# Kernel optimization log

Measured on AMD Instinct MI355X. Metric: run time of the kernel, lower is better.

## Reference

```python
"""Two-layer hybrid decoder trunk with parallel head groups (Hymba-style).

Each layer runs one pre-RMSNorm mixer sub-layer. A single combined input
projection feeds two head groups that read the same normalised input:
  * GLA group  : 4 heads of gated linear attention (key dim 64, value dim 128),
                 low-rank data-dependent forget gate, chunked causal form.
  * RWKV group : 8 heads of RWKV-7 time mixing (head size 64) with data-dependent
                 decay and the generalised delta-rule vector-valued state update.
Each group's output is multiplied by a SiLU gate path of its width (taken from
the same input projection). The gated outputs are concatenated (512 + 512 =
1024 mixing width) and sent through one output projection, then a plain
residual add. A final RMSNorm closes the trunk.

Inputs:  x (BATCH, SEQ, D_MODEL) float32 plus per-layer parameters stacked on a
         leading DEPTH axis.
Output:  (BATCH, SEQ, D_MODEL).
"""
import jax, jax.numpy as jnp
from jax import lax
import numpy as np

D_MODEL = 1024
BATCH = 2
SEQ = 8192
DEPTH = 2

D_MIX = D_MODEL
NORM_EPS = 1e-6

GLA_HEADS = 4
GLA_DK = 64
GLA_DV = 128
GLA_KW = GLA_HEADS * GLA_DK
GLA_VW = GLA_HEADS * GLA_DV
GLA_GATE_RANK = 16
GLA_TAU = 16.0
GLA_CHUNK = 64

RWKV_HEAD = 64
RWKV_W = D_MIX - GLA_VW
RWKV_HEADS = RWKV_W // RWKV_HEAD
RWKV_DECAY_RANK = 64
RWKV_A_RANK = 64
RWKV_GN_EPS = 64e-5

GLA_SPLITS = (GLA_KW, GLA_KW, GLA_VW, GLA_GATE_RANK, GLA_VW)
RWKV_SHIFT_SPLITS = (RWKV_W, RWKV_W, RWKV_W, RWKV_DECAY_RANK, RWKV_A_RANK)
GLA_IN = sum(GLA_SPLITS)
RWKV_SHIFT_W = sum(RWKV_SHIFT_SPLITS)
RWKV_IN = RWKV_SHIFT_W + RWKV_W
IN_WIDTH = GLA_IN + RWKV_IN


def _split(t, sizes):
    idx = np.cumsum(np.array(sizes))[:-1].tolist()
    return jnp.split(t, idx, axis=-1)


def _rmsnorm(x, w):
    xf = x.astype(jnp.float32)
    y = xf * lax.rsqrt(jnp.mean(xf * xf, axis=-1, keepdims=True) + NORM_EPS)
    return (y * w.astype(jnp.float32)).astype(x.dtype)


def _gla_chunked(q, k, v, log_a):
    """Causal gated linear attention, chunked form.
    q, k, log_a: (B, T, H, DK) float32; v: (B, T, H, DV). Returns (B, T, H, DV).
    S_t = diag(a_t) S_{t-1} + k_t^T v_t ;  o_t = q_t S_t."""
    B, T, H, DK = q.shape
    DV = v.shape[-1]
    C = GLA_CHUNK
    N = T // C

    def to_chunks(t):
        return t.reshape(B, N, C, H, t.shape[-1]).transpose(1, 0, 3, 2, 4)

    qc, kc, vc, gc = to_chunks(q), to_chunks(k), to_chunks(v), to_chunks(log_a)
    b = jnp.cumsum(gc, axis=3)
    b_last = b[:, :, :, -1:, :]
    q_in = qc * jnp.exp(b)
    k_in = kc * jnp.exp(-b)
    k_st = kc * jnp.exp(b_last - b)
    causal = jnp.tril(jnp.ones((C, C), dtype=bool))
    scores = jnp.einsum('nbhid,nbhjd->nbhij', q_in, k_in)
    scores = jnp.where(causal, scores, 0.0)
    o_intra = jnp.einsum('nbhij,nbhjv->nbhiv', scores, vc)
    d_state = jnp.einsum('nbhjd,nbhjv->nbhdv', k_st, vc)
    chunk_decay = jnp.exp(b_last[:, :, :, 0, :])

    def step(S, inp):
        dS, dec = inp
        return S * dec[..., None] + dS, S

    S0 = jnp.zeros((B, H, DK, DV), jnp.float32)
    _, S_prev = lax.scan(step, S0, (d_state, chunk_decay))
    o_inter = jnp.einsum('nbhid,nbhdv->nbhiv', q_in, S_prev)
    o = o_intra + o_inter
    return o.transpose(1, 0, 3, 2, 4).reshape(B, T, H, DV)


def _rwkv7_scan(r, decay, k, v, kk, a):
    """RWKV-7 generalised delta rule. All inputs (B, T, H, N) float32.
    S_t = S_{t-1} (diag(w_t) - kk_t^T (a_t * kk_t)) + v_t^T k_t ;  y_t = S_t r_t.
    S is (value dim, key dim)."""
    B, T, H, N = r.shape

    def step(S, inp):
        r_t, w_t, k_t, v_t, kk_t, a_t = inp
        sa = jnp.einsum('bhvk,bhk->bhv', S, -kk_t)
        S = (S * w_t[:, :, None, :]
             + sa[..., None] * (kk_t * a_t)[:, :, None, :]
             + v_t[..., None] * k_t[:, :, None, :])
        y = jnp.einsum('bhvk,bhk->bhv', S, r_t)
        return S, y

    xs = tuple(t.transpose(1, 0, 2, 3) for t in (r, decay, k, v, kk, a))
    S0 = jnp.zeros((B, H, N, N), jnp.float32)
    _, y = lax.scan(step, S0, xs)
    return y.transpose(1, 0, 2, 3)


def _hybrid_layer(x, norm_w, w_in, gla_gate_up, gla_gate_bias, gla_norm_w,
                  rwkv_mu, rwkv_w0, rwkv_w_up, rwkv_a0, rwkv_a_up, rwkv_k_k,
                  rwkv_k_a, rwkv_r_k, rwkv_ln_w, rwkv_ln_b, w_out):
    B, T, _ = x.shape
    f32 = jnp.float32
    h = _rmsnorm(x, norm_w)
    u = (h @ w_in).astype(f32)
    gla_u, rwkv_u = u[..., :GLA_IN], u[..., GLA_IN:]

    gq, gk, gv, glr, gg = _split(gla_u, GLA_SPLITS)
    log_a = jax.nn.log_sigmoid(glr @ gla_gate_up.astype(f32) + gla_gate_bias.astype(f32)) / GLA_TAU
    q = gq.reshape(B, T, GLA_HEADS, GLA_DK) * (GLA_DK ** -0.5)
    k = gk.reshape(B, T, GLA_HEADS, GLA_DK)
    v = gv.reshape(B, T, GLA_HEADS, GLA_DV)
    o = _gla_chunked(q, k, v, log_a.reshape(B, T, GLA_HEADS, GLA_DK))
    o = o * lax.rsqrt(jnp.mean(o * o, axis=-1, keepdims=True) + NORM_EPS) * gla_norm_w.astype(f32)
    gla_out = o.reshape(B, T, GLA_VW) * jax.nn.silu(gg)

    shifted_cols = rwkv_u[..., :RWKV_SHIFT_W]
    rg = rwkv_u[..., RWKV_SHIFT_W:]
    prev = jnp.pad(shifted_cols, ((0, 0), (1, 0), (0, 0)))[:, :-1]
    mixed = shifted_cols + (prev - shifted_cols) * rwkv_mu.astype(f32)
    r, rk, rv, wl, al = _split(mixed, RWKV_SHIFT_SPLITS)
    w = -jax.nn.softplus(-(rwkv_w0.astype(f32) + jnp.tanh(wl) @ rwkv_w_up.astype(f32))) - 0.5
    decay = jnp.exp(-jnp.exp(w))
    a = jax.nn.sigmoid(rwkv_a0.astype(f32) + al @ rwkv_a_up.astype(f32))
    kk = (rk * rwkv_k_k.astype(f32)).reshape(B, T, RWKV_HEADS, RWKV_HEAD)
    kk = kk / jnp.maximum(jnp.linalg.norm(kk, axis=-1, keepdims=True), 1e-12)
    rk = rk * (1.0 + (a - 1.0) * rwkv_k_a.astype(f32))
    hs = (B, T, RWKV_HEADS, RWKV_HEAD)
    r_h, k_h, v_h = r.reshape(hs), rk.reshape(hs), rv.reshape(hs)
    y = _rwkv7_scan(r_h, decay.reshape(hs), k_h, v_h, kk, a.reshape(hs))
    mu = jnp.mean(y, axis=-1, keepdims=True)
    var = jnp.mean(jnp.square(y - mu), axis=-1, keepdims=True)
    y = ((y - mu) * lax.rsqrt(var + RWKV_GN_EPS)).reshape(B, T, RWKV_W)
    y = y * rwkv_ln_w.astype(f32) + rwkv_ln_b.astype(f32)
    bonus = jnp.sum(r_h * k_h * rwkv_r_k.astype(f32), axis=-1, keepdims=True) * v_h
    rwkv_out = (y + bonus.reshape(B, T, RWKV_W)) * jax.nn.silu(rg)

    merged = jnp.concatenate([gla_out, rwkv_out], axis=-1).astype(x.dtype)
    return x + merged @ w_out


def setup_inputs(seed: int = 0) -> dict:
    key = jax.random.key(seed)
    ks = jax.random.split(key, 20)
    n = jax.random.normal
    L = DEPTH
    return {
        "x": n(ks[0], (BATCH, SEQ, D_MODEL), jnp.float32),
        "norm_w": 1.0 + 0.05 * n(ks[1], (L, D_MODEL), jnp.float32),
        "w_in": n(ks[2], (L, D_MODEL, IN_WIDTH), jnp.float32) * D_MODEL ** -0.5,
        "gla_gate_up": n(ks[3], (L, GLA_GATE_RANK, GLA_KW), jnp.float32) * GLA_GATE_RANK ** -0.5,
        "gla_gate_bias": 0.1 * n(ks[4], (L, GLA_KW), jnp.float32),
        "gla_norm_w": 1.0 + 0.05 * n(ks[5], (L, GLA_DV), jnp.float32),
        "rwkv_mu": jax.random.uniform(ks[6], (L, RWKV_SHIFT_W), jnp.float32),
        "rwkv_w0": jax.random.uniform(ks[7], (L, RWKV_W), jnp.float32, -6.0, -1.0),
        "rwkv_w_up": 0.1 * n(ks[8], (L, RWKV_DECAY_RANK, RWKV_W), jnp.float32),
        "rwkv_a0": 0.1 * n(ks[9], (L, RWKV_W), jnp.float32),
        "rwkv_a_up": 0.1 * n(ks[10], (L, RWKV_A_RANK, RWKV_W), jnp.float32),
        "rwkv_k_k": 0.85 + 0.05 * n(ks[11], (L, RWKV_W), jnp.float32),
        "rwkv_k_a": 1.0 + 0.05 * n(ks[12], (L, RWKV_W), jnp.float32),
        "rwkv_r_k": 0.1 * n(ks[13], (L, RWKV_HEADS, RWKV_HEAD), jnp.float32),
        "rwkv_ln_w": 1.0 + 0.05 * n(ks[14], (L, RWKV_W), jnp.float32),
        "rwkv_ln_b": 0.02 * n(ks[15], (L, RWKV_W), jnp.float32),
        "w_out": n(ks[16], (L, D_MIX, D_MODEL), jnp.float32) * D_MIX ** -0.5,
        "final_norm_w": 1.0 + 0.05 * n(ks[17], (D_MODEL,), jnp.float32),
    }


def reference(x, norm_w, w_in, gla_gate_up, gla_gate_bias, gla_norm_w, rwkv_mu,
              rwkv_w0, rwkv_w_up, rwkv_a0, rwkv_a_up, rwkv_k_k, rwkv_k_a,
              rwkv_r_k, rwkv_ln_w, rwkv_ln_b, w_out, final_norm_w):
    for l in range(DEPTH):
        x = _hybrid_layer(x, norm_w[l], w_in[l], gla_gate_up[l], gla_gate_bias[l],
                          gla_norm_w[l], rwkv_mu[l], rwkv_w0[l], rwkv_w_up[l],
                          rwkv_a0[l], rwkv_a_up[l], rwkv_k_k[l], rwkv_k_a[l],
                          rwkv_r_k[l], rwkv_ln_w[l], rwkv_ln_b[l], w_out[l])
    return _rmsnorm(x, final_norm_w)
```

## Files before the change

### kernel.hip

```cpp
#include <hip/hip_runtime.h>
#include <hip/hip_cooperative_groups.h>
#include <cstdio>
#include <cstdint>
namespace cg = cooperative_groups;
namespace pg8 {
#define PG8_LAS __attribute__((address_space(3)))
typedef unsigned short bf16_t;
typedef short bf16x8 __attribute__((ext_vector_type(8)));
typedef float f32x4 __attribute__((ext_vector_type(4)));
typedef unsigned u32x4 __attribute__((ext_vector_type(4)));
constexpr int BM = 256, BK = 64, HALF = 128, HTB = HALF * BK * 2  , STAGE_BYTES = 8 * HTB, NXCD = 8, WGM = 8;

__host__ __device__ __forceinline__ int lds_byte(int r, int c) { const int st = (r >> 4) * 2 + (c >> 5), rr = r & 15, cc = c & 31, ob = rr * 64 + cc * 2; return st * 1024 + (ob ^ (((ob >> 9) & 1) << 5)); }
__host__ __device__ __forceinline__ void stage_rc(int b, int& R, int& C) { const int st = b / 1024, sb = b % 1024, swz = sb ^ (((sb >> 9) & 1) << 5); R = (st >> 1) * 16 + swz / 64; C = (st & 1) * 32 + (swz % 64) / 2; }
__host__ __device__ __forceinline__ int perm32(int rho) { const int n = rho >> 4, i = rho & 15; return 8 * (i >> 2) + 4 * n + (i & 3); }

struct Unit { int pm, pn; };
struct Gemm { const bf16_t* A; const bf16_t* Bt; int M, N, K; };

struct StaticOrder {
    int nM, nN, nwg, G, c;
    __host__ __device__ void init(int M, int N, int G_, int c_) { nM = M / BM; nN = N / BM; nwg = nM * nN; G = G_; c = c_; }
    __host__ __device__ bool next(int i, Unit& u) const {
        const long L = (long)i * G + c; if (L >= nwg) return false;
// ... 101 lines not shown
        for (int t = 0; t < nt; t += 2) {
            const bool last = (t == nt - 2);
            const char* a1 = cA + (size_t)(t + 1) * kstep;
            const char* a2 = last ? nA : cA + (size_t)(t + 2) * kstep; const char* b2 = last ? nB : cB + (size_t)(t + 2) * kstep;
            const char* a3 = a2 + kstep; const char* b3 = b2 + kstep;
            if (last && has_next) S.a_ready(nxt);
            if constexpr (SP2) {
            PG8_LDB(B0, 0, 0); PG8_LDB(B1, 0, 1); PG8_SCHED; PG8_LDA(At, 0, 0); PG8_STAGE(PG8_SA(1, 1), a1 + hstep, voffA);
            PG8_WAIT_V(8); PG8_WAIT_L(0); PG8_BAR; PG8_MMA(0, 0, At, B0); PG8_MMA(0, 1, At, B1); PG8_BAR; PG8_SCHED;
            PG8_LDA(At, 0, 1); PG8_STAGE(PG8_SB(0, 0), b2, voffB); PG8_STAGE(PG8_SB(0, 1), b2 + hstep, voffB); PG8_STAGE(PG8_SA(0, 0), a2, voffA);
            PG8_WAIT_V(8); PG8_WAIT_L(0); PG8_BAR; PG8_MMA(1, 0, At, B0); PG8_MMA(1, 1, At, B1); PG8_BAR; PG8_SCHED;
            PG8_LDB(B0, 1, 0); PG8_LDB(B1, 1, 1); PG8_SCHED; PG8_LDA(At, 1, 0); PG8_STAGE(PG8_SA(0, 1), a2 + hstep, voffA);
            PG8_WAIT_V(8); PG8_WAIT_L(0); PG8_BAR; PG8_MMA(0, 0, At, B0); PG8_MMA(0, 1, At, B1); PG8_BAR; PG8_SCHED;
            PG8_LDA(At, 1, 1); PG8_STAGE(PG8_SB(1, 0), b3, voffB); PG8_STAGE(PG8_SB(1, 1), b3 + hstep, voffB); PG8_STAGE(PG8_SA(1, 0), a3, voffA);
            PG8_WAIT_V(8); PG8_WAIT_L(0); PG8_BAR; PG8_MMA(1, 0, At, B0); PG8_MMA(1, 1, At, B1); PG8_BAR; PG8_SCHED;
            } else {
            PG8_LDB(B0, 0, 0); PG8_SCHED; PG8_LDA(At, 0, 0); PG8_STAGE(PG8_SA(1, 1), a1 + hstep, voffA);
            PG8_WAIT_L(8); PG8_BAR; PG8_WAIT_L(0); PG8_MMA(0, 0, At, B0); PG8_BAR; PG8_SCHED;
            PG8_LDB(B1, 0, 1); PG8_STAGE(PG8_SB(0, 0), b2, voffB);
            PG8_BAR; PG8_WAIT_L(0); PG8_MMA(0, 1, At, B1); PG8_BAR;
            PG8_LDA(At, 0, 1); PG8_STAGE(PG8_SA(0, 0), a2, voffA);
            PG8_BAR; PG8_WAIT_L(0); PG8_MMA(1, 0, At, B0); PG8_BAR; PG8_SCHED;
            PG8_STAGE(PG8_SB(0, 1), b2 + hstep, voffB);
            PG8_WAIT_V(6); PG8_BAR; PG8_MMA(1, 1, At, B1); PG8_BAR;
            PG8_LDB(B0, 1, 0); PG8_SCHED; PG8_LDA(At, 1, 0); PG8_STAGE(PG8_SA(0, 1), a2 + hstep, voffA);
            PG8_WAIT_L(8); PG8_BAR; PG8_WAIT_L(0); PG8_MMA(0, 0, At, B0); PG8_BAR; PG8_SCHED;
            PG8_LDB(B1, 1, 1); PG8_STAGE(PG8_SB(1, 0), b3, voffB);
            PG8_BAR; PG8_WAIT_L(0); PG8_MMA(0, 1, At, B1); PG8_BAR;
            PG8_LDA(At, 1, 1); PG8_STAGE(PG8_SA(1, 0), a3, voffA);
            PG8_BAR; PG8_WAIT_L(0); PG8_MMA(1, 0, At, B0); PG8_BAR; PG8_SCHED;
            PG8_STAGE(PG8_SB(1, 1), b3 + hstep, voffB);
            PG8_WAIT_V(6); PG8_BAR; PG8_MMA(1, 1, At, B1); PG8_BAR;
            }
        }
        if constexpr (ALIGN_EPI) { if (wr == 0) PG8_BAR; }
        if constexpr (!Epi::AFTER_DRAIN) { E(acc, cur, wr, wc, fr, fq); S.done(cur); }
        if (!has_next) break;
#pragma unroll
        for (int a = 0; a < 2; ++a)
#pragma unroll
            for (int b = 0; b < 2; ++b)
#pragma unroll
                for (int m = 0; m < 4; ++m)
#pragma unroll
                    for (int n = 0; n < 2; ++n) acc[a][b][m][n] = (f32x4){0.f, 0.f, 0.f, 0.f};
        cur = nxt; cA = nA; cB = nB; ++ui;
        if constexpr (ALIGN_EPI) { if (wr == 1) PG8_BAR; }
    }
    PG8_WAIT_V(0);
    if constexpr (!ALIGN_EPI) { if (wr == 0) PG8_BAR; }
    PG8_BAR;
    if constexpr (Epi::AFTER_DRAIN) { E.fused(acc, cur, wr, wc, fr, fq, lds, wid, lane); S.done(cur); }
#undef PG8_SA
#undef PG8_SB
#undef PG8_STAGE
#undef PG8_LDA
#undef PG8_LDB
#undef PG8_MMA
#undef PG8_WAIT_V
#undef PG8_WAIT_L
#undef PG8_BAR
#undef PG8_SCHED
}
}
namespace pg8 {
struct EpiResid {
    static constexpr bool PERM = false, AFTER_DRAIN = false;
    const float* base; float* out; int ldc;
    __device__ __forceinline__ void operator()(const f32x4 (&acc)[2][2][4][2], const Unit& u, int wr, int wc, int fr, int fq) const {
        const int col0 = u.pn * BM + wc * 32 + 4 * fq;
#pragma unroll
        for (int ai = 0; ai < 2; ++ai)
#pragma unroll
            for (int m = 0; m < 4; ++m) { const size_t off = (size_t)(u.pm * BM + ai * HALF + wr * 64 + m * 16 + fr) * ldc + col0;
#pragma unroll
                for (int bj = 0; bj < 2; ++bj)
#pragma unroll
                    for (int n = 0; n < 2; ++n) { const f32x4 b = *(const f32x4*)(base + off + bj * HALF + n * 16); *(f32x4*)(out + off + bj * HALF + n * 16) = b + acc[ai][bj][m][n]; } }
    }
};
struct RangeOrder {
    int nM, nN, nwg, G, c, first, last;
    __host__ __device__ void init(int M, int N, int G_, int c_, int first_, int count_) { nM = M / BM; nN = N / BM; nwg = nM * nN; G = G_; c = c_; first = first_; last = first_ + count_; }
    __host__ __device__ bool next(int i, Unit& u) const {
        const long L = (long)first + (long)i * G + c; if (c < 0 || L >= last || L >= nwg) return false;
        int wgid = (int)L; { const int q = nwg / NXCD, r = nwg % NXCD, xcd = wgid % NXCD, off = wgid / NXCD; wgid = (xcd < r ? xcd * (q + 1) : r * (q + 1) + (xcd - r) * q) + off; }
        const int nig = WGM * nN, gid = wgid / nig, fm = gid * WGM, gsz = (nM - fm) < WGM ? (nM - fm) : WGM;
        u.pm = fm + ((wgid % nig) % gsz); u.pn = (wgid % nig) / gsz; return true;
    }
    __device__ __forceinline__ void a_ready(const Unit&) const {}
    __device__ __forceinline__ void done(const Unit&) const {}
};
struct EpiRmsRes {
    static constexpr bool PERM = false, AFTER_DRAIN = true;
    const float* base; float* out; bf16_t* xn; const float* w; float* slots; unsigned* cnt; int ldc; int mode;
    __device__ __forceinline__ void fused(f32x4 (&acc)[2][2][4][2], const Unit& u, int wr, int wc, int fr, int fq, PG8_LAS unsigned char* lds, int wid, int lane) const {
        const int col0 = u.pn * BM + wc * 32 + 4 * fq;
        PG8_LAS float* P = (PG8_LAS float*)lds; PG8_LAS float* S = (PG8_LAS float*)(lds + 4096);
#pragma unroll
        for (int ai = 0; ai < 2; ++ai)
#pragma unroll
            for (int m = 0; m < 4; ++m) { const size_t off = (size_t)(u.pm * BM + ai * HALF + wr * 64 + m * 16 + fr) * ldc + col0; float s = 0.f;
#pragma unroll
                for (int bj = 0; bj < 2; ++bj)
#pragma unroll
                    for (int n = 0; n < 2; ++n) { const f32x4 v = acc[ai][bj][m][n] + *(const f32x4*)(base + off + bj * HALF + n * 16); acc[ai][bj][m][n] = v; s += (v[0] * v[0] + v[1] * v[1]) + (v[2] * v[2] + v[3] * v[3]); }
                s += __shfl_xor(s, 16); s += __shfl_xor(s, 32);
                if (fq == 0) P[(ai * HALF + wr * 64 + m * 16 + fr) * 4 + wc] = s;
                if (m & 1) asm volatile("" ::: "memory"); }
        asm volatile("s_waitcnt lgkmcnt(0)" ::: "memory"); __builtin_amdgcn_s_barrier(); asm volatile("" ::: "memory");
        const int row = wid * 32 + (lane & 31);
        if (lane < 32) { const float tot = (P[row * 4 + 0] + P[row * 4 + 1]) + (P[row * 4 + 2] + P[row * 4 + 3]);
            __hip_atomic_store(slots + ((size_t)(u.pm * BM + row) * 4 + u.pn), tot, __ATOMIC_RELAXED, __HIP_MEMORY_SCOPE_AGENT); }
        asm volatile("s_waitcnt vmcnt(0)" ::: "memory");
        if (lane == 0) __hip_atomic_fetch_add(cnt + 64 * u.pm, 1u, __ATOMIC_RELAXED, __HIP_MEMORY_SCOPE_AGENT);
        if (wid == 0) { while ((unsigned)__builtin_amdgcn_readfirstlane(__hip_atomic_load(cnt + 64 * u.pm, __ATOMIC_RELAXED, __HIP_MEMORY_SCOPE_AGENT)) < 32u) __builtin_amdgcn_s_sleep(2);
            __builtin_amdgcn_fence(__ATOMIC_ACQUIRE, "agent"); }
        asm volatile("s_waitcnt vmcnt(0) lgkmcnt(0)" ::: "memory"); __builtin_amdgcn_s_barrier(); asm volatile("" ::: "memory");
        if (lane < 32) { const float* sl = slots + (size_t)(u.pm * BM + row) * 4; float q = 0.f;
#pragma unroll
            for (int t = 0; t < 4; ++t) q += __hip_atomic_load(sl + t, __ATOMIC_RELAXED, __HIP_MEMORY_SCOPE_AGENT);
            S[row] = 1.0f / sqrtf(q * (1.f / 1024.f) + 1e-6f); }
        asm volatile("s_waitcnt lgkmcnt(0)" ::: "memory"); __builtin_amdgcn_s_barrier(); asm volatile("" ::: "memory");
        f32x4 wv[2][2];
#pragma unroll
        for (int bj = 0; bj < 2; ++bj)
#pragma unroll
            for (int n = 0; n < 2; ++n) wv[bj][n] = *(const f32x4*)(w + col0 + bj * HALF + n * 16);
#pragma unroll
        for (int ai = 0; ai < 2; ++ai)
#pragma unroll
            for (int m = 0; m < 4; ++m) { const int r = ai * HALF + wr * 64 + m * 16 + fr; const float rs = S[r]; const size_t off = (size_t)(u.pm * BM + r) * ldc + col0;
#pragma unroll
                for (int bj = 0; bj < 2; ++bj)
#pragma unroll
                    for (int n = 0; n < 2; ++n) { const f32x4 v = acc[ai][bj][m][n]; const f32x4 nv = v * rs * wv[bj][n];
                        if (mode == 0) { *(f32x4*)(out + off + bj * HALF + n * 16) = v; typedef unsigned u32x2v __attribute__((ext_vector_type(2))); u32x2v pk; pk.x = cvt_pk_bf16(nv[0], nv[1]); pk.y = cvt_pk_bf16(nv[2], nv[3]);
                            *(u32x2v*)(xn + off + bj * HALF + n * 16) = pk; }
                        else *(f32x4*)(out + off + bj * HALF + n * 16) = nv; } }
    }
};
}
constexpr int NWAVES = 8, NTHR = 512;
constexpr int BATCH = 2, T = 8192, D = 1024, M = BATCH * T, MH = T;
constexpr int NIN = 3728, NPAD = 3840;
constexpr int C_GQ = 0, C_GK = 256, C_GV = 512, C_GLR = 1024, C_GG = 1040, C_R = 1552, C_K = 2064, C_V = 2576, C_WL = 3088, C_AL = 3152, C_RG = 3216;
constexpr size_t MiB = 1u << 20;
constexpr size_t WS_WIN = 1 * MiB, WIN_BYTES = (size_t)NPAD * D * 2;
constexpr size_t WS_WOUT = 16 * MiB, WOUT_BYTES = (size_t)D * D * 2;
constexpr size_t WS_XN = 20 * MiB;
constexpr size_t WS_U = 52 * MiB, WS_U1 = 193 * MiB, U_STRIDE = WS_U1 - WS_U;
constexpr size_t WS_SLOTS = 192 * MiB;
constexpr size_t WS_END = 254 * MiB;
constexpr int LDS_BYTES = 147456;
constexpr int EARLY_TILES = 224;

typedef unsigned short bf16;
typedef unsigned v4u __attribute__((ext_vector_type(4)));
typedef float f32x4 __attribute__((ext_vector_type(4)));
#define LDS_WAIT() asm volatile("s_waitcnt lgkmcnt(0)" ::: "memory")
#define LBAR() do { asm volatile("s_waitcnt lgkmcnt(0)" ::: "memory"); __builtin_amdgcn_s_barrier(); asm volatile("" ::: "memory"); } while (0)
__device__ __forceinline__ float bf2f(unsigned h) { return __uint_as_float(h << 16); }
__device__ __forceinline__ unsigned f2bf(float f) { unsigned u = __float_as_uint(f); return (u + 0x7fffu + ((u >> 16) & 1u)) >> 16; }
typedef __bf16 bf16x2_t __attribute__((ext_vector_type(2)));
typedef float f32x2_t __attribute__((ext_vector_type(2)));
__device__ __forceinline__ unsigned pk2(float lo, float hi) { const f32x2_t v = {lo, hi}; const bf16x2_t b = __builtin_convertvector(v, bf16x2_t); return __builtin_bit_cast(unsigned, b); }
__device__ __forceinline__ float wave_sum(float v) {
#pragma unroll
    for (int o = 1; o < 64; o <<= 1) v += __shfl_xor(v, o);
    return v;
}
__device__ __forceinline__ float sigm(float x) { return __builtin_amdgcn_rcpf(1.f + __expf(-x)); }
__device__ __forceinline__ float tanh_fast(float x) { return 1.f - 2.f * __builtin_amdgcn_rcpf(1.f + __expf(2.f * x)); }
__device__ __forceinline__ float rl(float v, int l) { return __int_as_float(__builtin_amdgcn_readlane(__float_as_int(v), l)); }

typedef short bf16x8 __attribute__((ext_vector_type(8)));
typedef unsigned v2u __attribute__((ext_vector_type(2)));
__device__ __forceinline__ v2u pack4(f32x4 v) { v2u r; r.x = pk2(v.x, v.y); r.y = pk2(v.z, v.w); return r; }
__device__ __forceinline__ void unpack8(v4u w, float* o) { o[0] = bf2f(w.x & 0xffffu); o[1] = bf2f(w.x >> 16); o[2] = bf2f(w.y & 0xffffu); o[3] = bf2f(w.y >> 16);
    o[4] = bf2f(w.z & 0xffffu); o[5] = bf2f(w.z >> 16); o[6] = bf2f(w.w & 0xffffu); o[7] = bf2f(w.w >> 16); }
__device__ __forceinline__ v4u pack8(const float* v) { v4u r; r.x = pk2(v[0], v[1]); r.y = pk2(v[2], v[3]); r.z = pk2(v[4], v[5]); r.w = pk2(v[6], v[7]); return r; }
struct Args { const float* in[18]; float* out; unsigned char* ws; };
typedef const Args __attribute__((address_space(4))) CArgs;
__device__ __forceinline__ CArgs* opaque_args() { CArgs* p = (CArgs*)__builtin_amdgcn_kernarg_segment_ptr(); asm volatile("" : "+s"(p)); return p; }
#define AA (*opaque_args())

__device__ __forceinline__ void rms_row2(const float* x0, const float* x1, const float* w, bf16* o0, bf16* o1, int lane) {
    const f32x4* r0 = (const f32x4*)x0 + lane; const f32x4* r1 = (const f32x4*)x1 + lane; const f32x4* wr = (const f32x4*)w + lane;
    f32x4 a[4], b[4]; float sa = 0.f, sb = 0.f;
#pragma unroll
    for (int j = 0; j < 4; ++j) { a[j] = r0[64 * j]; b[j] = r1[64 * j]; }
#pragma unroll
    for (int j = 0; j < 4; ++j) { sa += (a[j].x * a[j].x + a[j].y * a[j].y) + (a[j].z * a[j].z + a[j].w * a[j].w); sb += (b[j].x * b[j].x + b[j].y * b[j].y) + (b[j].z * b[j].z + b[j].w * b[j].w); }
    const float ra = rsqrtf(wave_sum(sa) * (1.f / D) + 1e-6f), rb = rsqrtf(wave_sum(sb) * (1.f / D) + 1e-6f);
#pragma unroll
    for (int j = 0; j < 4; ++j) { const f32x4 ww = wr[64 * j]; const f32x4 oa = a[j] * ra * ww, ob = b[j] * rb * ww;
        ((v2u*)o0 + lane)[64 * j] = pack4(oa); ((v2u*)o1 + lane)[64 * j] = pack4(ob); }
}
__device__ __forceinline__ void transpose_item(const float* W, int K, int N, int Npad, bf16* WT, float* scr, int item, int lane) {
    const int nblk = Npad / 32, kb = item / nblk, nb = item % nblk, k0 = 64 * kb, n0 = 32 * nb;
    const int n = n0 + (lane & 31);
#pragma unroll 8
    for (int i = 0; i < 32; ++i) { const int kk = 2 * i + (lane >> 5); scr[kk * 33 + (lane & 31)] = (n < N) ? W[(size_t)(k0 + kk) * N + n] : 0.f; }
    LDS_WAIT();
    const int c = lane & 7;
#pragma unroll
    for (int j = 0; j < 4; ++j) { const int nn = (lane >> 3) + 8 * j; const float* s = scr + (8 * c) * 33 + nn;
        v4u o; o.x = pk2(s[0 * 33], s[1 * 33]); o.y = pk2(s[2 * 33], s[3 * 33]); o.z = pk2(s[4 * 33], s[5 * 33]); o.w = pk2(s[6 * 33], s[7 * 33]);
        *(v4u*)(WT + (size_t)(n0 + nn) * K + k0 + 8 * c) = o; }
    LDS_WAIT();
}
__device__ __forceinline__ void transpose_tiles(const float* W, int K, int N, int Npad, bf16* WT, float* scr  , int first, int stride, int ntiles, int tid) {
    const int nblk = Npad / 64, kr = tid >> 4, nq = tid & 15;
    f32x4 v0 = {0.f, 0.f, 0.f, 0.f}, v1 = v0;
    if (first < ntiles) { const int kb = first / nblk, nb = first % nblk, n = 64 * nb + 4 * nq; if (n < N) { v0 = *(const f32x4*)(W + (size_t)(64 * kb + kr) * N + n); v1 = *(const f32x4*)(W + (size_t)(64 * kb + 32 + kr) * N + n); } }
#pragma unroll 1
    for (int it = first; it < ntiles; it += stride) {
        const int kb = it / nblk, nb = it % nblk;
        scr[kr * 65 + 4 * nq] = v0.x; scr[kr * 65 + 4 * nq + 1] = v0.y; scr[kr * 65 + 4 * nq + 2] = v0.z; scr[kr * 65 + 4 * nq + 3] = v0.w;
        scr[(32 + kr) * 65 + 4 * nq] = v1.x; scr[(32 + kr) * 65 + 4 * nq + 1] = v1.y; scr[(32 + kr) * 65 + 4 * nq + 2] = v1.z; scr[(32 + kr) * 65 + 4 * nq + 3] = v1.w;
        const int nx = it + stride; v0 = (f32x4){0.f, 0.f, 0.f, 0.f}; v1 = v0;
        if (nx < ntiles) { const int kb2 = nx / nblk, nb2 = nx % nblk, n = 64 * nb2 + 4 * nq; if (n < N) { v0 = *(const f32x4*)(W + (size_t)(64 * kb2 + kr) * N + n); v1 = *(const f32x4*)(W + (size_t)(64 * kb2 + 32 + kr) * N + n); } }
        LBAR();
        { const int n = tid >> 3, kc = tid & 7; const float* sp = scr + (8 * kc) * 65 + n; float o[8];
#pragma unroll
          for (int j = 0; j < 8; ++j) o[j] = sp[j * 65];
          *(v4u*)(WT + (size_t)(64 * nb + n) * K + 64 * kb + 8 * kc) = pack8(o); }
        LBAR();
    }
}
__device__ __forceinline__ void rms_row(const float* xrow, const float* w, bf16* obf, float* of32, int lane) {
    const f32x4* xr = (const f32x4*)xrow + lane; const f32x4* wr = (const f32x4*)w + lane;
    f32x4 v[4]; float s = 0.f;
#pragma unroll
    for (int j = 0; j < 4; ++j) { v[j] = xr[64 * j]; s += (v[j].x * v[j].x + v[j].y * v[j].y) + (v[j].z * v[j].z + v[j].w * v[j].w); }
    const float rs = rsqrtf(wave_sum(s) * (1.f / D) + 1e-6f);
#pragma unroll
    for (int j = 0; j < 4; ++j) { const f32x4 ww = wr[64 * j]; f32x4 o = v[j] * rs * ww;
        if (of32) ((f32x4*)of32 + lane)[64 * j] = o;
        else ((unsigned long long*)obf + lane)[64 * j] = (unsigned long long)pk2(o.x, o.y) | ((unsigned long long)pk2(o.z, o.w) << 32); }
}

constexpr int PITCH = 72, FP = 68, TP = 20;
constexpr int OFF_TW = 0, OFF_AL = 9216, OFF_ARK = 18432, OFF_XA = 27648, OFF_XW = 45056, OFF_AT = 63488, OFF_RT = 72704, OFF_BH = 81920, OFF_KH = 91136,
              OFF_BBT = 100352, OFF_KBT = 109568, OFF_VT = 118784, OFF_TII = 128000, OFF_TOT = 133120, OFF_BC = 135168;
constexpr int OFF_AAK = OFF_TW, OFF_ARB = OFF_AL, OFF_AAB = OFF_XA, OFF_XT = OFF_XW;
constexpr size_t WS_MC = 112 * MiB, WS_NC = 120 * MiB, WS_PP = 136 * MiB, WS_Y0 = 144 * MiB, WS_S0 = 152 * MiB, WS_DEC = 160 * MiB, WS_BON2 = 161 * MiB, WS_UPT = 162 * MiB;
constexpr int NUNIT = 1024;

__device__ __forceinline__ f32x4 mma2s(const bf16* Ab, int ak, const bf16* Bb, int bk, int g, f32x4 acc) {
    acc = __builtin_amdgcn_mfma_f32_16x16x32_bf16(*(const bf16x8*)(Ab + ((g ^ ak) << 3)), *(const bf16x8*)(Bb + ((g ^ bk) << 3)), acc, 0, 0, 0);
    acc = __builtin_amdgcn_mfma_f32_16x16x32_bf16(*(const bf16x8*)(Ab + (((g + 4) ^ ak) << 3)), *(const bf16x8*)(Bb + (((g + 4) ^ bk) << 3)), acc, 0, 0, 0);
    return acc;
}
#define SWK(row) (((row) >> 3) & 7)
#define SWC(row, t) ((row) * PITCH + ((((t) >> 3) ^ SWK(row)) << 3) + ((t) & 7))
__device__ __forceinline__ f32x4 mma2(const bf16* Arow, const bf16* Brow, f32x4 acc) {
    acc = __builtin_amdgcn_mfma_f32_16x16x32_bf16(*(const bf16x8*)(Arow), *(const bf16x8*)(Brow), acc, 0, 0, 0);
    acc = __builtin_amdgcn_mfma_f32_16x16x32_bf16(*(const bf16x8*)(Arow + 32), *(const bf16x8*)(Brow + 32), acc, 0, 0, 0);
    return acc;
}

__device__ __forceinline__ void r1_phase(CArgs& a, size_t uo, int l, unsigned char* L, int tid0) {
    asm volatile("" : "+v"(tid0));
    const int wave = __builtin_amdgcn_readfirstlane(tid0 >> 6);
    const bf16* U = (const bf16*)(a.ws + WS_U + uo);
    bf16* TW = (bf16*)(L + OFF_TW); bf16* ALm = (bf16*)(L + OFF_AL); bf16* ARK = (bf16*)(L + OFF_ARK); bf16* AAK = (bf16*)(L + OFF_AAK); bf16* ARB = (bf16*)(L + OFF_ARB);
    float* XA = (float*)(L + OFF_XA); float* XW = (float*)(L + OFF_XW); float* AAB = (float*)(L + OFF_AAB); bf16* XT = (bf16*)(L + OFF_XT);
    bf16* AT = (bf16*)(L + OFF_AT); bf16* RT = (bf16*)(L + OFF_RT); bf16* BH = (bf16*)(L + OFF_BH); bf16* KH = (bf16*)(L + OFF_KH);
    bf16* BBT = (bf16*)(L + OFF_BBT); bf16* KBT = (bf16*)(L + OFF_KBT); bf16* VT = (bf16*)(L + OFF_VT);
    float* TII = (float*)(L + OFF_TII); float* TOT = (float*)(L + OFF_TOT); float* BC = (float*)(L + OFF_BC);
    const bf16* UPT = (const bf16*)(a.ws + WS_UPT) + (size_t)l * 2 * 512 * 64;
    const float* mu = a.in[6] + l * 1664;
    float* WTS = (float*)(L + 135680);
    int hl = -1;
    v4u Pc0, Pc1, Pp0, Pp1, Lrc, Lkc, Lvc, Lrp, Lkp, Lvp; bf16x8 wfa0, wfa1;
#define R1_ISSUE(u_) do { const int lr_ = 64 * ((u_) >> 3) + (tid >> 3); const bf16* ub_ = U + (size_t)lr_ * NPAD; const bf16* up_ = ub_ + C_WL + 16 * (tid & 7); const bf16* uq_ = ub_ + 64 * ((u_) & 7) + 8 * (tid & 7); \
        Pc0 = *(const v4u*)up_; Pc1 = *(const v4u*)(up_ + 8); Lrc = *(const v4u*)(uq_ + C_R); Lkc = *(const v4u*)(uq_ + C_K); Lvc = *(const v4u*)(uq_ + C_V); \
        Pp0 = (v4u){0u, 0u, 0u, 0u}; Pp1 = Pp0; Lrp = Pp0; Lkp = Pp0; Lvp = Pp0; \
        if (lr_ > 0) { Pp0 = *(const v4u*)(up_ - NPAD); Pp1 = *(const v4u*)(up_ - NPAD + 8); Lrp = *(const v4u*)(uq_ + C_R - NPAD); Lkp = *(const v4u*)(uq_ + C_K - NPAD); Lvp = *(const v4u*)(uq_ + C_V - NPAD); } } while (0)
#pragma unroll 1
    for (int unit = blockIdx.x; unit < NUNIT; unit += gridDim.x) {
        int tid = tid0; asm volatile("" : "+v"(tid));
        const int lane = tid & 63, g = lane >> 4, c16 = lane & 15;
        const int ch = unit >> 3, h = unit & 7;
        if (h != hl) { hl = h; LBAR();
            if (tid < 64) { const int c = l * 512 + 64 * h + tid; WTS[tid] = a.in[7][c]; WTS[64 + tid] = a.in[9][c]; WTS[128 + tid] = a.in[11][c]; WTS[192 + tid] = a.in[12][c]; WTS[256 + tid] = a.in[13][c];
                WTS[320 + tid] = mu[64 * h + tid]; WTS[384 + tid] = mu[512 + 64 * h + tid]; WTS[448 + tid] = mu[1024 + 64 * h + tid]; }
            else if (tid < 192) WTS[512 + tid - 64] = mu[1536 + tid - 64];
            { const bf16* WT = UPT + (size_t)(wave >> 2) * 512 * 64 + (size_t)(64 * h + 16 * (wave & 3) + c16) * 64 + 8 * g; wfa0 = *(const bf16x8*)WT; wfa1 = *(const bf16x8*)(WT + 32); }
            LBAR(); }
        const int t = tid >> 3, dg = tid & 7, d0 = 8 * dg, lr = 64 * ch + t, hc = 64 * h + d0;
        if (unit == (int)blockIdx.x) R1_ISSUE(unit);
        {
            const int cg = tid & 7;
            float cu[16], pr[16], o[16]; unpack8(Pc0, cu); unpack8(Pc1, cu + 8); unpack8(Pp0, pr); unpack8(Pp1, pr + 8);
            const float* mp = WTS + 512 + 16 * cg;
#pragma unroll
            for (int i = 0; i < 16; ++i) { float mv = cu[i] + (pr[i] - cu[i]) * mp[i]; if (cg < 4) mv = tanh_fast(mv); o[i] = mv; }
            bf16* dst = (cg < 4 ? TW : ALm) + t * PITCH + 16 * (cg & 3);
            *(v4u*)dst = pack8(o); *(v4u*)(dst + 8) = pack8(o + 8);
        }
        LBAR();
        {
            const int q = wave >> 2, dt = wave & 3;
            const bf16x8 a0 = wfa0, a1 = wfa1;
            const bf16* Bm = q ? ALm : TW; float* X = q ? XA : XW;
#pragma unroll
            for (int tt = 0; tt < 4; ++tt) { const bf16* br = Bm + (16 * tt + c16) * PITCH + 8 * g; f32x4 acc = {0.f, 0.f, 0.f, 0.f};
                acc = __builtin_amdgcn_mfma_f32_16x16x32_bf16(a0, *(const bf16x8*)br, acc, 0, 0, 0);
                acc = __builtin_amdgcn_mfma_f32_16x16x32_bf16(a1, *(const bf16x8*)(br + 32), acc, 0, 0, 0);
                *(f32x4*)(X + (16 * tt + c16) * FP + 16 * dt + 4 * g) = acc; }
        }
        LBAR();
        float r[8], kq[8], v[8], al[8], be[8], lw[8];
        {
            float rc[8], rp[8], kc[8], kp[8], vc[8], vp[8];
            unpack8(Lrc, rc); unpack8(Lkc, kc); unpack8(Lvc, vc); unpack8(Lrp, rp); unpack8(Lkp, kp); unpack8(Lvp, vp);
            const float* w0p = WTS + d0; const float* a0p = WTS + 64 + d0; const float* kkp = WTS + 128 + d0;
            const float* kap = WTS + 192 + d0; const float* rkp = WTS + 256 + d0;
            float nn = 0.f, bon = 0.f, kk[8], av[8];
#pragma unroll
            for (int i = 0; i < 8; ++i) {
                const float xw = XW[t * FP + d0 + i] + w0p[i], xa = XA[t * FP + d0 + i] + a0p[i];
                lw[i] = -0.60653065971f * sigm(xw); av[i] = sigm(xa);
                r[i] = rc[i] + (rp[i] - rc[i]) * WTS[320 + d0 + i]; const float k = kc[i] + (kp[i] - kc[i]) * WTS[384 + d0 + i]; v[i] = vc[i] + (vp[i] - vc[i]) * WTS[448 + d0 + i];
                kk[i] = k * kkp[i]; nn += kk[i] * kk[i];
                kq[i] = k * (1.f + (av[i] - 1.f) * kap[i]); bon += r[i] * kq[i] * rkp[i];
            }
            nn += __shfl_xor(nn, 1); nn += __shfl_xor(nn, 2); nn += __shfl_xor(nn, 4);
            bon += __shfl_xor(bon, 1); bon += __shfl_xor(bon, 2); bon += __shfl_xor(bon, 4);
            const float inv = __builtin_amdgcn_rsqf(fmaxf(nn, 1e-24f));
#pragma unroll
            for (int i = 0; i < 8; ++i) { const float kn = kk[i] * inv; al[i] = -kn; be[i] = av[i] * kn; XW[t * FP + d0 + i] = lw[i]; }
            if (dg == 0) ((float*)(a.ws + WS_BON2))[lr * 8 + h] = bon;
        }
        LBAR();
        {
            const int d = tid & 63, tb = tid >> 6; float p[8]; float run = 0.f;
#pragma unroll
            for (int i = 0; i < 8; ++i) { run += XW[(8 * tb + i) * FP + d]; p[i] = run; }
            TOT[tb * 64 + d] = run;
            LBAR();
            float off = 0.f;
#pragma unroll
            for (int j = 0; j < 8; ++j) off += (j < tb) ? TOT[j * 64 + d] : 0.f;
#pragma unroll
            for (int i = 0; i < 8; ++i) XW[(8 * tb + i) * FP + d] = off + p[i];
            if (tb == 7) { BC[d] = off + run; BC[64 + d] = __expf(off + run); }
        }
        LBAR();
        {
            float at[8], rt[8], bh[8], kh[8];
#pragma unroll
            for (int i = 0; i < 8; ++i) { const float b = XW[t * FP + d0 + i];
                const float eb = __expf(b), enb = __builtin_amdgcn_rcpf(eb), ebp = __expf(b - lw[i]), ebc = BC[64 + d0 + i] * enb;
                at[i] = al[i] * ebp; rt[i] = r[i] * eb; bh[i] = be[i] * enb; kh[i] = kq[i] * enb;
                BBT[SWC(d0 + i, t)] = (bf16)f2bf(be[i] * ebc); KBT[SWC(d0 + i, t)] = (bf16)f2bf(kq[i] * ebc); VT[SWC(d0 + i, t)] = (bf16)f2bf(v[i]); }
            *(v4u*)(AT + t * PITCH + d0) = pack8(at); *(v4u*)(RT + t * PITCH + d0) = pack8(rt); *(v4u*)(BH + t * PITCH + d0) = pack8(bh); *(v4u*)(KH + t * PITCH + d0) = pack8(kh);
        }
        asm volatile("" ::: "memory");
        if (unit + (int)gridDim.x < NUNIT) R1_ISSUE(unit + (int)gridDim.x);
        LBAR();
        {
            const int q = wave >> 1, mh = wave & 1;
            const bf16* As = (q < 2) ? AT : RT; const bf16* Bs = (q & 1) ? KH : BH;
#pragma unroll
            for (int t2 = 0; t2 < 2; ++t2) { const int tt = 2 * mh + t2; const int tcol = 16 * tt + c16;
#pragma unroll
                for (int jt = 0; jt < 4; ++jt) {
                    f32x4 acc = {0.f, 0.f, 0.f, 0.f};
                    if (jt <= tt) { acc = mma2(Bs + (16 * jt + c16) * PITCH + 8 * g, As + tcol * PITCH + 8 * g, acc);
#pragma unroll
                        for (int j = 0; j < 4; ++j) { const int jj = 16 * jt + 4 * g + j; const bool keep = (q < 2) ? (jj < tcol) : (jj <= tcol); if (!keep) acc[j] = 0.f; } }
                    if (q == 0) *(f32x4*)(AAB + tcol * FP + 16 * jt + 4 * g) = acc;
                    else { bf16* dst = (q == 1 ? AAK : (q == 2 ? ARB : ARK)); *(v2u*)(dst + tcol * PITCH + 16 * jt + 4 * g) = pack4(acc); }
                } }
        }
        LBAR();
        f32x4 Z[4];
        {
            if (wave == 0) { const int i = g; float Tc[16];
#pragma unroll
                for (int tr = 0; tr < 16; ++tr) { float s0 = (c16 == tr) ? 1.f : 0.f, s1 = 0.f, s2 = 0.f, s3 = 0.f; const float* ar = AAB + (16 * i + tr) * FP + 16 * i;
#pragma unroll
                    for (int j = 0; j < 16; j += 4) { if (j < tr) s0 += ar[j] * Tc[j]; if (j + 1 < tr) s1 += ar[j + 1] * Tc[j + 1]; if (j + 2 < tr) s2 += ar[j + 2] * Tc[j + 2]; if (j + 3 < tr) s3 += ar[j + 3] * Tc[j + 3]; }
                    const float sv = (s0 + s1) + (s2 + s3); Tc[tr] = sv; TII[(i * 16 + tr) * TP + c16] = sv; } }
            if (wave < 4) {
#pragma unroll
                for (int i = 0; i < 4; ++i)
#pragma unroll
                    for (int j = 0; j < 4; ++j) Z[i][j] = bf2f(AT[(16 * i + 4 * g + j) * PITCH + 16 * wave + c16]);
            } else {
#pragma unroll
                for (int i = 0; i < 4; ++i) { f32x4 acc = {0.f, 0.f, 0.f, 0.f}; const int er = 16 * (wave - 4) + c16; Z[i] = mma2s(AAK + (16 * i + c16) * PITCH, 0, VT + er * PITCH, SWK(er), g, acc); }
            }
        }
        LBAR();
        {
            f32x4 X[4];
#pragma unroll
            for (int i = 0; i < 4; ++i) { f32x4 z = Z[i];
#pragma unroll
                for (int kb = 0; kb < 4; ++kb) if (kb < i) { const f32x4 av = *(const f32x4*)(AAB + (16 * i + c16) * FP + 16 * kb + 4 * g);
#pragma unroll
                    for (int s = 0; s < 4; ++s) z = __builtin_amdgcn_mfma_f32_16x16x4f32(av[s], X[kb][s], z, 0, 0, 0); }
                const f32x4 tv = *(const f32x4*)(TII + (i * 16 + c16) * TP + 4 * g); f32x4 x = {0.f, 0.f, 0.f, 0.f};
#pragma unroll
                for (int s = 0; s < 4; ++s) x = __builtin_amdgcn_mfma_f32_16x16x4f32(tv[s], z[s], x, 0, 0, 0);
                X[i] = x; }
#pragma unroll
            for (int i = 0; i < 4; ++i) *(v2u*)(XT + (16 * wave + c16) * PITCH + 16 * i + 4 * g) = pack4(X[i]);
        }
        LBAR();
        {
            const int q = wave >> 1, hh = wave & 1;
            bf16* MCg = (bf16*)(a.ws + WS_MC) + (size_t)unit * 4096; float* NCg = (float*)(a.ws + WS_NC) + (size_t)unit * 4096;
            bf16* PPg = (bf16*)(a.ws + WS_PP) + (size_t)unit * 4096; bf16* Y0g = (bf16*)(a.ws + WS_Y0) + (size_t)unit * 4096;
#pragma unroll
            for (int t2 = 0; t2 < 2; ++t2) { const int ti = 2 * hh + t2;
#pragma unroll
                for (int tj = 0; tj < 4; ++tj) { f32x4 acc = {0.f, 0.f, 0.f, 0.f}; const int cc = 16 * tj + c16, rr = 16 * ti + 4 * g;
                    if (q == 0) { acc = mma2s(XT + (16 * ti + c16) * PITCH, 0, BBT + cc * PITCH, SWK(cc), g, acc); *(v2u*)(MCg + cc * 64 + (ti >> 1) * 32 + g * 8 + (ti & 1) * 4) = pack4(acc); }
                    else if (q == 1) { const int ar = 16 * ti + c16; acc = mma2s(BBT + ar * PITCH, SWK(ar), XT + (64 + cc) * PITCH, 0, g, acc); acc = mma2s(KBT + ar * PITCH, SWK(ar), VT + cc * PITCH, SWK(cc), g, acc);
                        *(f32x4*)(NCg + cc * 64 + rr) = acc; }
                    else if (q == 2) { acc = mma2(XT + (16 * ti + c16) * PITCH + 8 * g, ARB + cc * PITCH + 8 * g, acc);
                        const v2u rv = *(const v2u*)(RT + cc * PITCH + rr); acc[0] += bf2f(rv.x & 0xffffu); acc[1] += bf2f(rv.x >> 16); acc[2] += bf2f(rv.y & 0xffffu); acc[3] += bf2f(rv.y >> 16);
                        *(v2u*)(PPg + cc * 64 + rr) = pack4(acc); }
                    else { acc = mma2(XT + (64 + 16 * ti + c16) * PITCH + 8 * g, ARB + cc * PITCH + 8 * g, acc); { const int ar = 16 * ti + c16; acc = mma2s(VT + ar * PITCH, SWK(ar), ARK + cc * PITCH, 0, g, acc); }
                        *(v2u*)(Y0g + cc * 64 + rr) = pack4(acc); }
                } }
            if (tid < 64) ((float*)(a.ws + WS_DEC))[unit * 64 + tid] = BC[64 + tid];
        }
        LBAR();
    }
}

#define LAS3 __attribute__((address_space(3)))
constexpr int R2_SLOT = 12544, R2_NS = 10, R2_FLAGS = R2_SLOT * R2_NS;
__device__ __forceinline__ void r2_scan(CArgs& a, int chain, unsigned char* L, int tid) {
    asm volatile("" : "+v"(tid));
    const int lane = tid & 63, wave = __builtin_amdgcn_readfirstlane(tid >> 6);
    const int h = chain >> 2, e0 = 16 * (chain & 3), g = lane >> 4, c16 = lane & 15;
    volatile LAS3 unsigned* flg = (volatile LAS3 unsigned*)(LAS3 unsigned char*)(L + R2_FLAGS);
    if (tid < 32) flg[tid] = 0u;
    if (tid >= 64 && tid < 64 + R2_NS) *(volatile LAS3 unsigned*)(LAS3 unsigned char*)(L + (tid - 64) * R2_SLOT + 12288 + 252) = 0xffffffffu;
    __syncthreads();
    const bf16* MC = (const bf16*)(a.ws + WS_MC); const float* NC = (const float*)(a.ws + WS_NC); const float* DEC = (const float*)(a.ws + WS_DEC);
    if (wave != 0) {
        int mco[8], nco[4];
#pragma unroll
        for (int q = 0; q < 8; ++q) { const int pos = 64 * q + lane, row = pos >> 3, kc = (pos & 7) ^ (row & 7); mco[q] = row * 64 + kc * 8; }
#pragma unroll
        for (int q = 0; q < 4; ++q) { const int pos = 64 * q + lane, e = pos >> 4, dc = (pos & 15) ^ e; nco[q] = (e0 + e) * 64 + dc * 4; }
#pragma unroll 1
        for (int c = wave - 1; c < 128; c += 7) {
            while ((int)flg[16] < c - (R2_NS - 1)) __builtin_amdgcn_s_sleep(1);
            LAS3 unsigned char* slot = (LAS3 unsigned char*)(L + (c % R2_NS) * R2_SLOT);
            const size_t unit = (size_t)c * 8 + h;
#pragma unroll
            for (int q = 0; q < 8; ++q) __builtin_amdgcn_global_load_lds((const unsigned*)(MC + unit * 4096 + mco[q]), (LAS3 unsigned*)(slot + q * 1024), 16, 0, 0);
#pragma unroll
            for (int q = 0; q < 4; ++q) __builtin_amdgcn_global_load_lds((const unsigned*)(NC + unit * 4096 + nco[q]), (LAS3 unsigned*)(slot + 8192 + q * 1024), 16, 0, 0);
            __builtin_amdgcn_global_load_lds((const unsigned*)(DEC + unit * 64 + lane), (LAS3 unsigned*)(slot + 12288), 4, 0, 0);
        }
        asm volatile("s_waitcnt vmcnt(0)" ::: "memory");
    } else {
        bf16* S0 = (bf16*)(a.ws + WS_S0) + (size_t)h * 4096 + (e0 + c16) * 64 + 4 * g;
        f32x4 S[4];
#pragma unroll
        for (int m = 0; m < 4; ++m) S[m] = (f32x4){0.f, 0.f, 0.f, 0.f};
        int avail = 0;
        const LAS3 unsigned char* Lb = (const LAS3 unsigned char*)L;
        const int offA0 = (c16 * 8 + (g ^ (c16 & 7))) * 16, offA1 = (c16 * 8 + ((4 + g) ^ (c16 & 7))) * 16;
        int offN[4];
#pragma unroll
        for (int mt = 0; mt < 4; ++mt) offN[mt] = 8192 + (c16 * 16 + ((4 * mt + g) ^ c16)) * 16;
        const int offD = 12288 + 16 * g;
#define R2_MARKS(s_) (*(volatile LAS3 unsigned*)(LAS3 unsigned char*)(L + (s_) * R2_SLOT + 12288 + 252))
#define R2_WAITS(c_, s_) do { while (avail <= (c_)) { const unsigned f0_ = R2_MARKS(s_), f1_ = R2_MARKS(((s_) + 1) % R2_NS), f2_ = R2_MARKS(((s_) + 2) % R2_NS); \
            if (f0_ != 0xffffffffu) { avail = (c_) + 1; if (f1_ != 0xffffffffu) { avail = (c_) + 2; if (f2_ != 0xffffffffu) avail = (c_) + 3; } } \
            else __builtin_amdgcn_s_sleep(0); } asm volatile("" ::: "memory"); } while (0)
        v4u A[2][4][2]; f32x4 Nn[2][4], Dd[2][4];
#define R2_READS(s_, p_) do { _Pragma("unroll") for (int mt = 0; mt < 4; ++mt) { \
                A[p_][mt][0] = *(const LAS3 v4u*)(Lb + (s_) * R2_SLOT + mt * 2048 + offA0); A[p_][mt][1] = *(const LAS3 v4u*)(Lb + (s_) * R2_SLOT + mt * 2048 + offA1); \
                Nn[p_][mt] = *(const LAS3 f32x4*)(Lb + (s_) * R2_SLOT + offN[mt]); Dd[p_][mt] = *(const LAS3 f32x4*)(Lb + (s_) * R2_SLOT + mt * 64 + offD); } } while (0)
        R2_WAITS(0, 0); R2_READS(0, 0);
        asm volatile("s_waitcnt lgkmcnt(0)" ::: "memory");
#pragma unroll 1
        for (int c0 = 0; c0 < 128; c0 += R2_NS) {
#pragma unroll
            for (int k = 0; k < R2_NS; ++k) { const int c = c0 + k;
                if (c < 128) {
                    R2_MARKS(k) = 0xffffffffu; flg[16] = (unsigned)(c + 1);
                    if (c + 1 < 128) { R2_WAITS(c + 1, (k + 1) % R2_NS); R2_READS((k + 1) % R2_NS, (k + 1) & 1); }
                    bf16* sp = S0 + (size_t)c * (8 * 4096); v2u sb[4];
#pragma unroll
                    for (int m = 0; m < 4; ++m) { sb[m] = pack4(S[m]); *(v2u*)(sp + 16 * m) = sb[m]; }
                    const v4u b0 = {sb[0].x, sb[0].y, sb[1].x, sb[1].y}, b1 = {sb[2].x, sb[2].y, sb[3].x, sb[3].y};
                    const bf16x8 B0 = __builtin_bit_cast(bf16x8, b0), B1 = __builtin_bit_cast(bf16x8, b1);
                    f32x4 acc[4];
#pragma unroll
                    for (int mt = 0; mt < 4; ++mt) acc[mt] = __builtin_amdgcn_mfma_f32_16x16x32_bf16(__builtin_bit_cast(bf16x8, A[k & 1][mt][0]), B0, Nn[k & 1][mt] + S[mt] * Dd[k & 1][mt], 0, 0, 0);
#pragma unroll
                    for (int mt = 0; mt < 4; ++mt) S[mt] = __builtin_amdgcn_mfma_f32_16x16x32_bf16(__builtin_bit_cast(bf16x8, A[k & 1][mt][1]), B1, acc[mt], 0, 0, 0);
                    asm volatile("s_waitcnt lgkmcnt(0)" ::: "memory");
                } }
        }
#undef R2_WAITS
#undef R2_MARKS
#undef R2_READS
#define R2_READ 0
#undef R2_READ
    }
    __syncthreads();
// ... 370 lines not shown
```

Measured before the change: 938.0 us.

## Assign each block a chunk and four heads to reuse token-shift mix computation

```diff
diff --git a/kernel.hip b/kernel.hip
--- a/kernel.hip
+++ b/kernel.hip
@@ -277,7 +277,7 @@
 constexpr size_t WS_U = 52 * MiB, WS_U1 = 193 * MiB, U_STRIDE = WS_U1 - WS_U;
 constexpr size_t WS_SLOTS = 192 * MiB;
 constexpr size_t WS_END = 254 * MiB;
-constexpr int LDS_BYTES = 147456;
+constexpr int LDS_BYTES = 163840;
 constexpr int EARLY_TILES = 224;
 
 typedef unsigned short bf16;
@@ -390,7 +390,8 @@
     asm volatile("" : "+v"(tid0));
     const int wave = __builtin_amdgcn_readfirstlane(tid0 >> 6);
     const bf16* U = (const bf16*)(a.ws + WS_U + uo);
-    bf16* TW = (bf16*)(L + OFF_TW); bf16* ALm = (bf16*)(L + OFF_AL); bf16* ARK = (bf16*)(L + OFF_ARK); bf16* AAK = (bf16*)(L + OFF_AAK); bf16* ARB = (bf16*)(L + OFF_ARB);
+    bf16* TW = (bf16*)(L + 138240 + 2560); bf16* ALm = (bf16*)(L + 138240 + 2560 + 9216);
+    bf16* ARK = (bf16*)(L + OFF_ARK); bf16* AAK = (bf16*)(L + OFF_AAK); bf16* ARB = (bf16*)(L + OFF_ARB);
     float* XA = (float*)(L + OFF_XA); float* XW = (float*)(L + OFF_XW); float* AAB = (float*)(L + OFF_AAB); bf16* XT = (bf16*)(L + OFF_XT);
     bf16* AT = (bf16*)(L + OFF_AT); bf16* RT = (bf16*)(L + OFF_RT); bf16* BH = (bf16*)(L + OFF_BH); bf16* KH = (bf16*)(L + OFF_KH);
     bf16* BBT = (bf16*)(L + OFF_BBT); bf16* KBT = (bf16*)(L + OFF_KBT); bf16* VT = (bf16*)(L + OFF_VT);
@@ -398,34 +399,36 @@
     const bf16* UPT = (const bf16*)(a.ws + WS_UPT) + (size_t)l * 2 * 512 * 64;
     const float* mu = a.in[6] + l * 1664;
     float* WTS = (float*)(L + 135680);
-    int hl = -1;
-    v4u Pc0, Pc1, Pp0, Pp1, Lrc, Lkc, Lvc, Lrp, Lkp, Lvp; bf16x8 wfa0, wfa1;
-#define R1_ISSUE(u_) do { const int lr_ = 64 * ((u_) >> 3) + (tid >> 3); const bf16* ub_ = U + (size_t)lr_ * NPAD; const bf16* up_ = ub_ + C_WL + 16 * (tid & 7); const bf16* uq_ = ub_ + 64 * ((u_) & 7) + 8 * (tid & 7); \
-        Pc0 = *(const v4u*)up_; Pc1 = *(const v4u*)(up_ + 8); Lrc = *(const v4u*)(uq_ + C_R); Lkc = *(const v4u*)(uq_ + C_K); Lvc = *(const v4u*)(uq_ + C_V); \
-        Pp0 = (v4u){0u, 0u, 0u, 0u}; Pp1 = Pp0; Lrp = Pp0; Lkp = Pp0; Lvp = Pp0; \
-        if (lr_ > 0) { Pp0 = *(const v4u*)(up_ - NPAD); Pp1 = *(const v4u*)(up_ - NPAD + 8); Lrp = *(const v4u*)(uq_ + C_R - NPAD); Lkp = *(const v4u*)(uq_ + C_K - NPAD); Lvp = *(const v4u*)(uq_ + C_V - NPAD); } } while (0)
+    const int ch = (int)blockIdx.x >> 1, hbase = 4 * ((int)blockIdx.x & 1);
+    v4u Lrc, Lkc, Lvc, Lrp, Lkp, Lvp; bf16x8 wfa0, wfa1; float pw[8];
+#define R1_ISSUE(h_) do { const int lr_ = 64 * ch + (tid >> 3); const bf16* uq_ = U + (size_t)lr_ * NPAD + 64 * (h_) + 8 * (tid & 7); \
+        Lrc = *(const v4u*)(uq_ + C_R); Lkc = *(const v4u*)(uq_ + C_K); Lvc = *(const v4u*)(uq_ + C_V); Lrp = (v4u){0u, 0u, 0u, 0u}; Lkp = Lrp; Lvp = Lrp; \
+        if (lr_ > 0) { Lrp = *(const v4u*)(uq_ + C_R - NPAD); Lkp = *(const v4u*)(uq_ + C_K - NPAD); Lvp = *(const v4u*)(uq_ + C_V - NPAD); } \
+        if (tid < 64) { const int c_ = l * 512 + 64 * (h_) + tid; pw[0] = a.in[7][c_]; pw[1] = a.in[9][c_]; pw[2] = a.in[11][c_]; pw[3] = a.in[12][c_]; pw[4] = a.in[13][c_]; \
+            pw[5] = mu[64 * (h_) + tid]; pw[6] = mu[512 + 64 * (h_) + tid]; pw[7] = mu[1024 + 64 * (h_) + tid]; } \
+        { const bf16* WT_ = UPT + (size_t)(wave >> 2) * 512 * 64 + (size_t)(64 * (h_) + 16 * (wave & 3) + (tid & 15)) * 64 + 8 * ((tid & 63) >> 4); wfa0 = *(const bf16x8*)WT_; wfa1 = *(const bf16x8*)(WT_ + 32); } } while (0)
+    {
+        int tid = tid0; asm volatile("" : "+v"(tid));
+        R1_ISSUE(hbase);
+        const int t = tid >> 3, cg = tid & 7, lr = 64 * ch + t; const bf16* up = U + (size_t)lr * NPAD + C_WL + 16 * cg;
+        const v4u c0 = *(const v4u*)up, c1 = *(const v4u*)(up + 8); v4u p0 = {0u, 0u, 0u, 0u}, p1 = p0;
+        if (lr > 0) { p0 = *(const v4u*)(up - NPAD); p1 = *(const v4u*)(up - NPAD + 8); }
+        float cu[16], pr[16], o[16]; unpack8(c0, cu); unpack8(c1, cu + 8); unpack8(p0, pr); unpack8(p1, pr + 8);
+        const float* mp = mu + 1536 + 16 * cg;
+#pragma unroll
+        for (int i = 0; i < 16; ++i) { float mv = cu[i] + (pr[i] - cu[i]) * mp[i]; if (cg < 4) mv = tanh_fast(mv); o[i] = mv; }
+        bf16* dst = (cg < 4 ? TW : ALm) + t * PITCH + 16 * (cg & 3);
+        *(v4u*)dst = pack8(o); *(v4u*)(dst + 8) = pack8(o + 8);
+    }
 #pragma unroll 1
-    for (int unit = blockIdx.x; unit < NUNIT; unit += gridDim.x) {
+    for (int hi = 0; hi < 4; ++hi) {
         int tid = tid0; asm volatile("" : "+v"(tid));
         const int lane = tid & 63, g = lane >> 4, c16 = lane & 15;
-        const int ch = unit >> 3, h = unit & 7;
-        if (h != hl) { hl = h; LBAR();
-            if (tid < 64) { const int c = l * 512 + 64 * h + tid; WTS[tid] = a.in[7][c]; WTS[64 + tid] = a.in[9][c]; WTS[128 + tid] = a.in[11][c]; WTS[192 + tid] = a.in[12][c]; WTS[256 + tid] = a.in[13][c];
-                WTS[320 + tid] = mu[64 * h + tid]; WTS[384 + tid] = mu[512 + 64 * h + tid]; WTS[448 + tid] = mu[1024 + 64 * h + tid]; }
-            else if (tid < 192) WTS[512 + tid - 64] = mu[1536 + tid - 64];
-            { const bf16* WT = UPT + (size_t)(wave >> 2) * 512 * 64 + (size_t)(64 * h + 16 * (wave & 3) + c16) * 64 + 8 * g; wfa0 = *(const bf16x8*)WT; wfa1 = *(const bf16x8*)(WT + 32); }
-            LBAR(); }
+        const int h = hbase + hi, unit = ch * 8 + h;
         const int t = tid >> 3, dg = tid & 7, d0 = 8 * dg, lr = 64 * ch + t, hc = 64 * h + d0;
-        if (unit == (int)blockIdx.x) R1_ISSUE(unit);
-        {
-            const int cg = tid & 7;
-            float cu[16], pr[16], o[16]; unpack8(Pc0, cu); unpack8(Pc1, cu + 8); unpack8(Pp0, pr); unpack8(Pp1, pr + 8);
-            const float* mp = WTS + 512 + 16 * cg;
-#pragma unroll
-            for (int i = 0; i < 16; ++i) { float mv = cu[i] + (pr[i] - cu[i]) * mp[i]; if (cg < 4) mv = tanh_fast(mv); o[i] = mv; }
-            bf16* dst = (cg < 4 ? TW : ALm) + t * PITCH + 16 * (cg & 3);
-            *(v4u*)dst = pack8(o); *(v4u*)(dst + 8) = pack8(o + 8);
-        }
+        if (tid < 64) {
+#pragma unroll
+            for (int q = 0; q < 8; ++q) WTS[64 * q + tid] = pw[q]; }
         LBAR();
         {
             const int q = wave >> 2, dt = wave & 3;
@@ -485,7 +488,7 @@
             *(v4u*)(AT + t * PITCH + d0) = pack8(at); *(v4u*)(RT + t * PITCH + d0) = pack8(rt); *(v4u*)(BH + t * PITCH + d0) = pack8(bh); *(v4u*)(KH + t * PITCH + d0) = pack8(kh);
         }
         asm volatile("" ::: "memory");
-        if (unit + (int)gridDim.x < NUNIT) R1_ISSUE(unit + (int)gridDim.x);
+        if (hi + 1 < 4) R1_ISSUE(h + 1);
         LBAR();
         {
             const int q = wave >> 1, mh = wave & 1;
```

New measurement: 922.3 us. Within noise of the previous version (-1.7%).
